# Performance work log

Measured on AMD Instinct MI355X. Metric: run time of the kernel, lower is better.

Reference implementation:

```python
import math
import jax, jax.numpy as jnp
from jax import lax
import numpy as np

D_MODEL = 1024
BATCH = 8
SEQ = 4096
DEPTH = 2
DEC_BATCH = 8
DEC_SEQ = 64

CHUNK = 64
N_META = 16
EPS = 1e-6
F32 = jnp.float32

SSD_HEADS = 8
SSD_HEAD_DIM = 64
SSD_INNER = SSD_HEADS * SSD_HEAD_DIM
SSD_GROUPS = 2
SSD_STATE = 128
SSD_CONV = 4
SSD_CONV_DIM = SSD_INNER + 2 * SSD_GROUPS * SSD_STATE
SSD_IN = SSD_INNER + SSD_CONV_DIM + SSD_HEADS

RW_HEADS = 8
RW_HEAD_DIM = 64
RW_DIM = RW_HEADS * RW_HEAD_DIM
RW_DECAY_LORA = 64
RW_A_LORA = 64
RW_GATE_LORA = 128
RW_IN = 3 * RW_DIM + RW_DECAY_LORA + RW_A_LORA + RW_GATE_LORA
RW_GN_EPS = 64e-5

HG_HEADS = 4
HG_KEY = 128
HG_VAL = 128
HG_KDIM = HG_HEADS * HG_KEY
HG_VDIM = HG_HEADS * HG_VAL
HG_IN = 2 * HG_KDIM + 2 * HG_VDIM

D_MIX = SSD_INNER + RW_DIM + HG_VDIM
N_IN = SSD_IN + RW_IN + HG_IN
D_FF = -(-8 * D_MODEL // (3 * 256)) * 256
EXP_CLAMP = 60.0


def _split(a, sizes):
    return jnp.split(a, np.cumsum(sizes)[:-1].tolist(), axis=-1)


def _rmsnorm(x, w):
    xf = x.astype(F32)
    y = xf * lax.rsqrt(jnp.mean(jnp.square(xf), -1, keepdims=True) + EPS)
    return (y * w.astype(F32)).astype(x.dtype)


def _group_rmsnorm(x, w, n_groups):
    shp = x.shape
    xf = x.astype(F32).reshape(shp[:-1] + (n_groups, shp[-1] // n_groups))
    y = xf * lax.rsqrt(jnp.mean(jnp.square(xf), -1, keepdims=True) + EPS)
    return y.reshape(shp) * w.astype(F32)


def _group_layernorm(x, w, b, n_groups, eps):
    shp = x.shape
    xf = x.astype(F32).reshape(shp[:-1] + (n_groups, shp[-1] // n_groups))
    mu = jnp.mean(xf, -1, keepdims=True)
    var = jnp.mean(jnp.square(xf - mu), -1, keepdims=True)
    y = (xf - mu) * lax.rsqrt(var + eps)
    return y.reshape(shp) * w.astype(F32) + b.astype(F32)


def _masked_exp(diff, mask):
    return jnp.where(mask, jnp.exp(jnp.where(mask, diff, 0.0)), 0.0)


def _causal_conv(u, buf, w, b):
    up = jnp.concatenate([buf.astype(u.dtype), u], axis=1)
    T = u.shape[1]
    y = sum(up[:, j:j + T] * w[j] for j in range(SSD_CONV)) + b
    return jax.nn.silu(y), up[:, -(SSD_CONV - 1):]


def _token_shift(u, prev, mu):
    shifted = jnp.concatenate([prev[:, None].astype(u.dtype), u[:, :-1]], axis=1)
    return u + (shifted - u) * mu, u[:, -1]


def _ssd_chunk_scan(x, loga, Bm, Cm, h0, chunk):
    b, T = x.shape[:2]
    n = T // chunk
    R = SSD_HEADS // SSD_GROUPS
    mask = jnp.tril(jnp.ones((chunk, chunk), bool))[None, :, :, None, None]

    def blocks(a):
        return jnp.moveaxis(a.astype(F32).reshape((b, n, chunk) + a.shape[2:]), 1, 0)

    def step(h, inp):
        xc, ac, bc, cc = inp
        xg = xc.reshape(b, chunk, SSD_GROUPS, R, SSD_HEAD_DIM)
        cum = jnp.cumsum(ac, axis=1).reshape(b, chunk, SSD_GROUPS, R)
        L = _masked_exp(cum[:, :, None] - cum[:, None], mask)
        cb = jnp.einsum('bign,bjgn->bijg', cc, bc)
        y = jnp.einsum('bijgr,bjgrp->bigrp', L * cb[..., None], xg)
        y = y + jnp.einsum('bign,bgrpn->bigrp', cc, h) * jnp.exp(cum)[..., None]
        h = h * jnp.exp(cum[:, -1])[..., None, None] + jnp.einsum(
            'bjgrp,bjgn->bgrpn', xg * jnp.exp(cum[:, -1:] - cum)[..., None], bc)
        return h, y

    hg0 = h0.astype(F32).reshape(b, SSD_GROUPS, R, SSD_HEAD_DIM, SSD_STATE)
    hT, ys = lax.scan(step, hg0, (blocks(x), blocks(loga), blocks(Bm), blocks(Cm)))
    y = jnp.moveaxis(ys, 0, 1).reshape(b, T, SSD_HEADS, SSD_HEAD_DIM)
    return y, hT.reshape(b, SSD_HEADS, SSD_HEAD_DIM, SSD_STATE)


def _gla_chunk_scan(q, k, v, logf, S0, chunk):
    b, T, H, K = q.shape
    n = T // chunk
    mask = jnp.tril(jnp.ones((chunk, chunk), bool))[None, :, :, None, None]

    def blocks(a):
        return jnp.moveaxis(a.astype(F32).reshape((b, n, chunk) + a.shape[2:]), 1, 0)

    def step(S, inp):
        qc, kc, vc, fc = inp
        cum = jnp.cumsum(fc, axis=1)
        dec = _masked_exp(cum[:, :, None] - cum[:, None], mask)
        A = jnp.einsum('bijhk,bjhk->bijh', dec * qc[:, :, None], kc)
        o = jnp.einsum('bijh,bjhv->bihv', A, vc) + jnp.einsum('bihk,bhkv->bihv', qc * jnp.exp(cum), S)
        S = S * jnp.exp(cum[:, -1])[..., None] + jnp.einsum(
            'bjhk,bjhv->bhkv', kc * jnp.exp(cum[:, -1:] - cum), vc)
        return S, o

    ST, os_ = lax.scan(step, S0.astype(F32), tuple(blocks(a) for a in (q, k, v, logf)))
    return jnp.moveaxis(os_, 0, 1).reshape(b, T, H, v.shape[-1]), ST


def _rwkv7_scan(r, w, k, v, a, bb, S0):
    def step(S, inp):
        rt, wt, kt, vt, at, bt = inp
        sa = jnp.einsum('bhvk,bhk->bhv', S, at)
        S = S * wt[:, :, None, :] + sa[..., None] * bt[:, :, None, :] + vt[..., None] * kt[:, :, None, :]
        return S, jnp.einsum('bhvk,bhk->bhv', S, rt)

    xs = tuple(jnp.moveaxis(t.astype(F32), 1, 0) for t in (r, w, k, v, a, bb))
    ST, outs = lax.scan(step, S0.astype(F32), xs)
    return jnp.moveaxis(outs, 0, 1), ST


def _run_segments(scan_fn, arrays, state, segs):
    outs, start = [], 0
    for length, chunk in segs:
        y, state = scan_fn(*[a[:, start:start + length] for a in arrays], state, chunk)
        outs.append(y)
        start += length
    return jnp.concatenate(outs, axis=1), state


def _lower_bounds(logits):
    s = jax.nn.softmax(logits.astype(F32), axis=0)
    return jnp.cumsum(s, axis=0) - s[0]


def _mixer(h, l, ssm0, conv0, rw0, shift0, hg0, segs, p):
    b, T, _ = h.shape
    proj = jnp.einsum('btd,dn->btn', h, p['w_in'][l])
    z, xbc, dt_raw, rw_in, hg_in = _split(proj, [SSD_INNER, SSD_CONV_DIM, SSD_HEADS, RW_IN, HG_IN])

    xbc, conv_new = _causal_conv(xbc, conv0, p['conv_w'][l], p['conv_b'][l])
    xs, Bm, Cm = _split(xbc.astype(F32), [SSD_INNER, SSD_GROUPS * SSD_STATE, SSD_GROUPS * SSD_STATE])
    dt = jax.nn.softplus(dt_raw.astype(F32) + p['dt_bias'][l])
    loga = -jnp.exp(p['a_log'][l].astype(F32)) * dt
    xh = xs.reshape(b, T, SSD_HEADS, SSD_HEAD_DIM)
    y_ssd, ssm_new = _run_segments(
        _ssd_chunk_scan,
        (xh * dt[..., None], loga, Bm.reshape(b, T, SSD_GROUPS, SSD_STATE), Cm.reshape(b, T, SSD_GROUPS, SSD_STATE)),
        ssm0, segs)
    y_ssd = (y_ssd + p['d_skip'][l][:, None] * xh).reshape(b, T, SSD_INNER)
    y_ssd = _group_rmsnorm(y_ssd * jax.nn.silu(z.astype(F32)), p['ssd_norm_w'][l], SSD_GROUPS)

    rw_in, shift_new = _token_shift(rw_in, shift0, p['rw_mu'][l])
    r, k, v, xw, xa, xg = _split(rw_in.astype(F32), [RW_DIM] * 3 + [RW_DECAY_LORA, RW_A_LORA, RW_GATE_LORA])
    logw = -jax.nn.softplus(-(p['rw_w0'][l] + jnp.tanh(xw) @ p['rw_w2'][l])) - 0.5
    decay = jnp.exp(-jnp.exp(logw))
    a = jax.nn.sigmoid(p['rw_a0'][l] + xa @ p['rw_a2'][l])
    g = jax.nn.sigmoid(xg) @ p['rw_g2'][l]
    heads = lambda t: t.reshape(b, T, RW_HEADS, RW_HEAD_DIM)
    kk = heads(k * p['rw_kk'][l])
    kk = kk * lax.rsqrt(jnp.sum(kk * kk, -1, keepdims=True) + 1e-12)
    k = k * (1.0 + (a - 1.0) * p['rw_ka'][l])
    rh, kh, vh, ah = heads(r), heads(k), heads(v), heads(a)
    o_rw, rw_new = _rwkv7_scan(rh, heads(decay), kh, vh, -kk, kk * ah, rw0)
    o_rw = _group_layernorm(o_rw.reshape(b, T, RW_DIM), p['rw_lnx_w'][l], p['rw_lnx_b'][l], RW_HEADS, RW_GN_EPS)
    bonus = jnp.sum(rh * kh * p['rw_rk'][l].reshape(RW_HEADS, RW_HEAD_DIM), -1, keepdims=True) * vh
    y_rw = (o_rw + bonus.reshape(b, T, RW_DIM)) * g

    q, fz, inp, gg = _split(hg_in.astype(F32), [HG_KDIM, HG_KDIM, HG_VDIM, HG_VDIM])
    lb = _lower_bounds(p['hg_lb_logits'])[l]
    logf = jax.nn.log_sigmoid(fz) + jnp.log1p(lb * jnp.exp(jnp.minimum(-fz, EXP_CLAMP)))
    kg = (1.0 - lb) * jax.nn.sigmoid(-fz)
    hk = lambda t: t.reshape(b, T, HG_HEADS, HG_KEY)
    o_hg, hg_new = _run_segments(
        _gla_chunk_scan, (hk(q), hk(kg), inp.reshape(b, T, HG_HEADS, HG_VAL), hk(logf)), hg0, segs)
    y_hg = _group_rmsnorm(o_hg.reshape(b, T, HG_VDIM), p['hg_norm_w'][l], HG_HEADS) * jax.nn.silu(gg)

    y = jnp.concatenate([y_ssd, y_rw, y_hg], axis=-1).astype(h.dtype)
    out = jnp.einsum('btm,md->btd', y, p['w_out'][l])
    dt_ = h.dtype
    return out, (ssm_new.astype(dt_), conv_new.astype(dt_), rw_new.astype(dt_),
                 shift_new.astype(dt_), hg_new.astype(dt_))


def _swiglu(h, wg, wu, wd):
    return (jax.nn.silu(h @ wg) * (h @ wu)) @ wd


def _trunk(x, states, segs, p):
    new = [[] for _ in range(5)]
    for l in range(DEPTH):
        st = [s[l] for s in states]
        m, ns = _mixer(_rmsnorm(x, p['norm1_w'][l]), l, *st, segs, p)
        x = x + m
        x = x + _swiglu(_rmsnorm(x, p['norm2_w'][l]), p['w_gate'][l], p['w_up'][l], p['w_down'][l])
        for lst, s in zip(new, ns):
            lst.append(s)
    return _rmsnorm(x, p['final_norm_w']), [jnp.stack(lst) for lst in new]


def setup_inputs(seed: int = 0) -> dict:
    k = jax.random.split(jax.random.key(seed), 40)

    def nrm(i, shape, scale):
        return jax.random.normal(k[i], shape, jnp.float32) * scale

    L = DEPTH
    dt0 = jnp.exp(jax.random.uniform(k[12], (L, SSD_HEADS), jnp.float32, math.log(1e-3), math.log(1e-1)))
    return {
        'x_prompt': nrm(0, (BATCH, SEQ, D_MODEL), 1.0),
        'x_sample': nrm(1, (DEC_BATCH, DEC_SEQ, D_MODEL), 1.0),
        'state_ssm': nrm(2, (L, DEC_BATCH, SSD_HEADS, SSD_HEAD_DIM, SSD_STATE), 0.1),
        'state_conv': nrm(3, (L, DEC_BATCH, SSD_CONV - 1, SSD_CONV_DIM), 1.0),
        'state_rwkv': nrm(4, (L, DEC_BATCH, RW_HEADS, RW_HEAD_DIM, RW_HEAD_DIM), 0.1),
        'state_shift': nrm(5, (L, DEC_BATCH, RW_IN), 1.0),
# ... rest of the reference not shown
```

## Files before the change

### kernel.hip

```cpp
#include <hip/hip_runtime.h>
#include <hip/hip_bf16.h>
#include <hip/hip_cooperative_groups.h>
#include <cstdio>
namespace cg = cooperative_groups;

#ifndef MEGA
#define MEGA 1
#endif

typedef unsigned short u16;
using bf16x8 = __attribute__((ext_vector_type(8))) short;
using f32x16 = __attribute__((ext_vector_type(16))) float;
using f32x4v = __attribute__((ext_vector_type(4))) float;

constexpr int DM = 1024;
constexpr int M_TOT = 33408;
constexpr int M_PROMPT = 32896;
constexpr int T_P = 4112;
constexpr int LDP = 5376;
constexpr int N_IN = 5384;
constexpr int D_FF = 2816;
constexpr int NBLK16 = M_TOT / 16;
constexpr int C_Z = 0, C_R = 512, C_GG = 1024, C_XBC = 1536, C_K = 2560, C_V = 3072, C_XW = 3584, C_XA = 3648,
              C_XG = 3712, C_Q = 3840, C_F = 4352, C_I = 4864;
constexpr long O_YP = 0, O_YS = 33554432, O_PSSM = 34078720, O_PCONV = 35127296, O_PRWKV = 35176448,
               O_PSHIFT = 35700736, O_PHGRN = 35729408, O_SSSM = 36777984, O_SCONV = 37826560,
               O_SRWKV = 37875712, O_SSHIFT = 38400000, O_SHGRN = 38428672;

constexpr long OFF_W1T = 0, OFF_WOT = 5505024, OFF_WGU = 7077888, OFF_WDT = 12845056, OFF_W2T = 15728640, OFF_A2T = 15761408, OFF_G2T = 15794176, WB_TOTAL = 15859712;
constexpr long FOFF_RS = 0, FOFF_DTRAW = 33408, FOFF_RKS = 300672, FB_TOTAL = 567936;
struct Params {
  const float *x_prompt, *x_sample, *state_ssm, *state_conv, *state_rwkv, *state_shift, *state_hgrn, *meta,
      *norm1_w, *w_in, *conv_w, *conv_b, *dt_bias, *a_log, *d_skip, *ssd_norm_w, *rw_mu, *rw_w0, *rw_w2, *rw_a0,
      *rw_a2, *rw_g2, *rw_kk, *rw_ka, *rw_rk, *rw_lnx_w, *rw_lnx_b, *hg_lb, *hg_norm_w, *w_out, *norm2_w, *w_gate,
      *w_up, *w_down, *final_w;
  float* out;
  u16 *XB, *PROJ, *WB, *BND, *BND2, *ORW, *RWX;
  float *FB;
  unsigned* bar;
};

__device__ __forceinline__ u16 f2bf(float f) {
  unsigned u = __float_as_uint(f);
  u += 0x7fffu + ((u >> 16) & 1u);
  return (u16)(u >> 16);
}
__device__ __forceinline__ float bf2f(u16 h) { return __uint_as_float(((unsigned)h) << 16); }
__device__ __forceinline__ float frcp_(float x) { return __builtin_amdgcn_rcpf(x); }
__device__ __forceinline__ float sigmoidf_(float x) { return frcp_(1.f + __expf(-x)); }
__device__ __forceinline__ float siluf_(float x) { return x * frcp_(1.f + __expf(-x)); }
__device__ __forceinline__ float softplusf_(float x) { return x > 20.f ? x : log1pf(__expf(x)); }

template <int CTRL>
__device__ __forceinline__ float dppf(float v) {
  return __int_as_float(__builtin_amdgcn_update_dpp(0, __float_as_int(v), CTRL, 0xF, 0xF, true));
}
__device__ __forceinline__ float sum16(float v) {
  v += dppf<0xB1>(v);
  v += dppf<0x4E>(v);
  v += dppf<0x141>(v);
  v += dppf<0x140>(v);
  return v;
}
__device__ __forceinline__ void sum16x2(float& a, float& b) {
  a += dppf<0xB1>(a); b += dppf<0xB1>(b);
  a += dppf<0x4E>(a); b += dppf<0x4E>(b);
  a += dppf<0x141>(a); b += dppf<0x141>(b);
  a += dppf<0x140>(a); b += dppf<0x140>(b);
}
__device__ __forceinline__ float sum64(float v) {
  v = sum16(v);
  v += __shfl_xor(v, 16);
  v += __shfl_xor(v, 32);
  return v;
}

#define NOPK(x) asm("" : "+v"(x))
__device__ __forceinline__ int opaque_tid() {
  int t = threadIdx.x;
  asm volatile("" : "+v"(t));
  return t;
}
__device__ __forceinline__ int opaque_s(int v) {
  asm volatile("" : "+s"(v));
  return v;
}
#define BID opaque_s((int)blockIdx.x)
#define NBLK opaque_s((int)gridDim.x)
__device__ __forceinline__ int seq_base(int s) { return s < 8 ? s * T_P : M_PROMPT + (s - 8) * 64; }
__device__ __forceinline__ int seq_len(int s) { return s < 8 ? T_P : 64; }

__device__ __forceinline__ void phase_embed(const Params& p) {
  const long n4 = (long)M_TOT * 256;
  for (long idx = (long)BID * 256 + threadIdx.x, st_ = (long)NBLK * 256; idx < n4; idx += st_) {
    int m = (int)(idx >> 8), c4 = ((int)idx & 255) * 4;
    const float* src;
    if (m < M_PROMPT) {
      int b = m / T_P, t = m - b * T_P;
      src = (t < 16) ? p.meta + (long)t * DM : p.x_prompt + ((long)b * 4096 + (t - 16)) * DM;
    } else {
      src = p.x_sample + (long)(m - M_PROMPT) * DM;
    }
    float4 v = *(const float4*)(src + c4);
    ushort4 o;
    o.x = f2bf(v.x); o.y = f2bf(v.y); o.z = f2bf(v.z); o.w = f2bf(v.w);
    *(ushort4*)(p.XB + (long)m * DM + c4) = o;
  }
}

template <bool HAS_SCALE>
__device__ __forceinline__ void conv_tile(const float* __restrict__ src, int ldsrc, int srccol0, const float* __restrict__ scale,
                          u16* __restrict__ dst, int K, int k0, int n0, float* tile  ) {
  const int tid = opaque_tid();
  __syncthreads();
  {
    int nn = tid & 63, kb = tid >> 6;
#pragma unroll
    for (int i = 0; i < 16; ++i) {
      int kk = kb + 4 * i;
      float v = src[(long)(k0 + kk) * ldsrc + srccol0 + nn];
      if (HAS_SCALE) v *= scale[k0 + kk];
      tile[kk * 65 + nn] = v;
    }
  }
  __syncthreads();
  {
    int nn = tid >> 2, kq = (tid & 3) * 16;
    u16* d = dst + (long)(n0 + nn) * K + k0 + kq;
#pragma unroll
    for (int j = 0; j < 16; j += 2) {
      unsigned w = f2bf(tile[(kq + j) * 65 + nn]) | ((unsigned)f2bf(tile[(kq + j + 1) * 65 + nn]) << 16);
      *(unsigned*)(d + j) = w;
    }
  }
}

__device__ __forceinline__ int w1_srccol(int n0) {
  if (n0 < 512) return n0;
  if (n0 < 1024) return n0 - 512 + 1544;
  if (n0 < 1536) return n0 - 1024 + 4872;
  if (n0 < 2560) return n0 - 1536 + 512;
  if (n0 < 3840) return n0 - 2560 + 2056;
  return n0 - 3840 + 3336;
}

constexpr int CV_W1 = 16 * 84, CV_WO = 24 * 16, CV_WGU = 16 * 88, CV_WD = 44 * 16;
constexpr int CV_LORA = 32;
constexpr int CV_TOTAL = CV_W1 + CV_WO + CV_WGU + CV_WD + CV_LORA;

__device__ __forceinline__ void phase_convert(const Params& p, int l, float* smem) {
  for (int u = BID, nb_ = NBLK; u < CV_TOTAL; u += nb_) {
    if (u < CV_W1) {
      int kt = u % 16, nt = u / 16;
      conv_tile<true>(p.w_in + (long)l * DM * N_IN, N_IN, w1_srccol(nt * 64), p.norm1_w + l * DM, (p.WB + OFF_W1T), 1024, kt * 64,
                nt * 64, smem);
    } else if (u < CV_W1 + CV_WO) {
      int v = u - CV_W1;
      int kt = v % 24, nt = v / 24;
      conv_tile<false>(p.w_out + (long)l * 1536 * DM, DM, nt * 64, nullptr, (p.WB + OFF_WOT), 1536, kt * 64, nt * 64, smem);
    } else if (u < CV_W1 + CV_WO + CV_WGU) {
      int v = u - CV_W1 - CV_WO;
      int kt = v % 16, nt = v / 16;
      const float* wg = p.w_gate + (long)l * DM * D_FF;
      const float* wu = p.w_up + (long)l * DM * D_FF;
      const float* sc = p.norm2_w + l * DM;
      const int tid = opaque_tid();
      __syncthreads();
      {
        int nn = tid & 63, kb = tid >> 6;
        const float* src = (nn < 32) ? wg : wu;
        int col = nt * 32 + (nn & 31);
#pragma unroll
        for (int i = 0; i < 16; ++i) {
          int kk = kb + 4 * i;
          smem[kk * 65 + nn] = src[(long)(kt * 64 + kk) * D_FF + col] * sc[kt * 64 + kk];
        }
      }
      __syncthreads();
      {
        int nn = tid >> 2, kq = (tid & 3) * 16;
        u16* d = (p.WB + OFF_WGU) + (long)(nt * 64 + nn) * 1024 + kt * 64 + kq;
#pragma unroll
        for (int j = 0; j < 16; j += 2) {
          unsigned w = f2bf(smem[(kq + j) * 65 + nn]) | ((unsigned)f2bf(smem[(kq + j + 1) * 65 + nn]) << 16);
          *(unsigned*)(d + j) = w;
        }
      }
    } else if (u >= CV_W1 + CV_WO + CV_WGU + CV_WD) {
      int v = u - (CV_W1 + CV_WO + CV_WGU + CV_WD);
      const int tid = opaque_tid();
#pragma unroll 4
      for (int i = 0; i < 16; ++i) {
        int e = v * 4096 + i * 256 + tid;
        if (e < 32768) {
          int n = e >> 6, k = e & 63;
          (p.WB + OFF_W2T)[e] = f2bf(p.rw_w2[(long)l * 64 * 512 + k * 512 + n]);
        } else if (e < 65536) {
          int e2 = e - 32768, n = e2 >> 6, k = e2 & 63;
          (p.WB + OFF_A2T)[e2] = f2bf(p.rw_a2[(long)l * 64 * 512 + k * 512 + n]);
        } else {
          int e2 = e - 65536, n = e2 >> 7, k = e2 & 127;
          (p.WB + OFF_G2T)[e2] = f2bf(p.rw_g2[(long)l * 128 * 512 + k * 512 + n]);
        }
      }
    } else {
      int v = u - CV_W1 - CV_WO - CV_WGU;
      int kt = v % 44, nt = v / 44;
      conv_tile<false>(p.w_down + (long)l * D_FF * DM, DM, nt * 64, nullptr, (p.WB + OFF_WDT), D_FF, kt * 64, nt * 64, smem);
    }
  }
}

template <bool WITH_DT>
__device__ __forceinline__ void phase_rowstat(const Params& p, int l, float* smem) {
  const int tid = opaque_tid(), lane = tid & 63, wid = tid >> 6;
  float* dtw = smem;
  if (WITH_DT) {
    __syncthreads();
    const float* w = p.w_in + (long)l * DM * N_IN + 1536;
    const float* nw = p.norm1_w + l * DM;
    for (int i = tid; i < 8192; i += 256) {
      int k = i >> 3, h = i & 7;
      dtw[i] = w[(long)k * N_IN + h] * nw[k];
    }
    __syncthreads();
  }
  for (int blk = BID, nb_ = NBLK; blk < NBLK16; blk += nb_) {
    for (int rr = wid; rr < 16; rr += 4) {
      int m = blk * 16 + rr;
      float ss = 0.f;
      float d[8];
#pragma unroll
      for (int h = 0; h < 8; ++h) d[h] = 0.f;
#pragma unroll 1
      for (int j = 0; j < 4; ++j) {
        int k0 = lane * 4 + 256 * j;
        uint2 raw = *(const uint2*)(p.XB + (long)m * DM + k0);
        float xs[4] = {bf2f((u16)(raw.x & 0xffff)), bf2f((u16)(raw.x >> 16)), bf2f((u16)(raw.y & 0xffff)),
                       bf2f((u16)(raw.y >> 16))};
#pragma unroll
        for (int e = 0; e < 4; ++e) {
          float x = xs[e];
          ss += x * x;
          if (WITH_DT) {
            float4 w0 = *(const float4*)(dtw + (k0 + e) * 8);
            float4 w1 = *(const float4*)(dtw + (k0 + e) * 8 + 4);
            d[0] += x * w0.x; d[1] += x * w0.y; d[2] += x * w0.z; d[3] += x * w0.w;
            d[4] += x * w1.x; d[5] += x * w1.y; d[6] += x * w1.z; d[7] += x * w1.w;
          }
        }
      }
      ss = sum64(ss);
      float rs = rsqrtf(ss * (1.f / 1024.f) + 1e-6f);
      if (WITH_DT) {
#pragma unroll
        for (int h = 0; h < 8; ++h) d[h] = sum64(d[h]);
        if (lane == 0) {
#pragma unroll
          for (int h = 0; h < 8; ++h) (p.FB + FOFF_DTRAW)[(long)m * 8 + h] = d[h] * rs;
        }
      }
      if (lane == 0) (p.FB + FOFF_RS)[m] = rs;
    }
  }
}

constexpr int G_BK = 32, G_LDS_ROW = 80;
constexpr int G_OPER_BYTES = 128 * G_LDS_ROW;
template <int MODE>
__device__ __forceinline__ void phase_gemm(const Params& p, const u16* __restrict__ A, int lda, const u16* __restrict__ Bt, int K,
                           int nN, char* smem) {
  const int tid = opaque_tid(), lane = tid & 63, wid = tid >> 6, wm = wid >> 1, wn = wid & 1;
  const int nM = M_TOT / 128;
  const int ntiles = nM * nN;
  const int nk = K / G_BK;
  const int lrow = tid >> 2, lkc = tid & 3;
  for (int tile = BID, nb_ = NBLK; tile < ntiles; tile += nb_) {
    constexpr int GM = 32;
    int grp = tile / (GM * nN);
    int first_m = grp * GM;
    int gsz = min(GM, nM - first_m);
    int rem = tile - grp * GM * nN;
    int pm = first_m + rem % gsz, pn = rem / gsz;
    const u16* gA = A + (long)(pm * 128 + lrow) * lda + lkc * 8;
    const u16* gB = Bt + (long)(pn * 128 + lrow) * K + lkc * 8;
    f32x16 acc[2][2];
#pragma unroll
    for (int i = 0; i < 2; ++i)
#pragma unroll
      for (int j = 0; j < 2; ++j)
#pragma unroll
        for (int r = 0; r < 16; ++r) acc[i][j][r] = 0.f;
    uint4 xa0, xa1, xb0, xb1, ya0, ya1, yb0, yb1;
#define G_LOAD(S, KT)                                                  \
  {                                                                    \
    S##a0 = *(const uint4*)(gA + (KT) * G_BK);                         \
    S##a1 = *(const uint4*)(gA + (long)64 * lda + (KT) * G_BK);        \
    S##b0 = *(const uint4*)(gB + (KT) * G_BK);                         \
    S##b1 = *(const uint4*)(gB + (long)64 * K + (KT) * G_BK);          \
  }
#define G_STORE(S, BUF)                                                \
  {                                                                    \
    char* dA = smem + (BUF) * 2 * G_OPER_BYTES;                        \
    char* dB = dA + G_OPER_BYTES;                                      \
    *(uint4*)(dA + lrow * G_LDS_ROW + lkc * 16) = S##a0;               \
    *(uint4*)(dA + (lrow + 64) * G_LDS_ROW + lkc * 16) = S##a1;        \
    *(uint4*)(dB + lrow * G_LDS_ROW + lkc * 16) = S##b0;               \
    *(uint4*)(dB + (lrow + 64) * G_LDS_ROW + lkc * 16) = S##b1;        \
  }
#define G_COMPUTE(BUF)                                                                           \
  {                                                                                              \
    const char* sA = smem + (BUF) * 2 * G_OPER_BYTES;                                            \
    const char* sB = sA + G_OPER_BYTES;                                                          \
    _Pragma("unroll") for (int ks = 0; ks < 2; ++ks) {                                           \
      bf16x8 af[2], bfr[2];                                                                      \
      const int koff = (ks * 16 + (lane >> 5) * 8) * 2;                                          \
      _Pragma("unroll") for (int i = 0; i < 2; ++i)                                              \
        af[i] = *(const bf16x8*)(sA + (wm * 64 + i * 32 + (lane & 31)) * G_LDS_ROW + koff);      \
      _Pragma("unroll") for (int j = 0; j < 2; ++j)                                              \
        bfr[j] = *(const bf16x8*)(sB + (wn * 64 + j * 32 + (lane & 31)) * G_LDS_ROW + koff);     \
      __builtin_amdgcn_s_setprio(1);                                                             \
      _Pragma("unroll") for (int i = 0; i < 2; ++i)                                              \
        _Pragma("unroll") for (int j = 0; j < 2; ++j)                                            \
          acc[i][j] = __builtin_amdgcn_mfma_f32_32x32x16_bf16(af[i], bfr[j], acc[i][j], 0, 0, 0); \
      __builtin_amdgcn_s_setprio(0);                                                             \
    }                                                                                            \
  }
    G_LOAD(x, 0);
    G_LOAD(y, 1);
    __builtin_amdgcn_sched_barrier(0);
    __syncthreads();
    G_STORE(x, 0);
    __syncthreads();
    for (int kt = 0; kt < nk; kt += 2) {
      if (kt + 2 < nk) G_LOAD(x, kt + 2);
      __builtin_amdgcn_sched_barrier(0);
      G_COMPUTE(0);
      __builtin_amdgcn_sched_barrier(0);
      G_STORE(y, 1);
      __syncthreads();
      if (kt + 3 < nk) G_LOAD(y, kt + 3);
      __builtin_amdgcn_sched_barrier(0);
      G_COMPUTE(1);
      __builtin_amdgcn_sched_barrier(0);
      if (kt + 2 < nk) G_STORE(x, 0);
      __syncthreads();
    }
#undef G_LOAD
#undef G_STORE
#undef G_COMPUTE
    const int colb = pn * 128 + wn * 64 + (lane & 31);
    const int rowb = pm * 128 + wm * 64 + 4 * (lane >> 5);
    if (MODE == 1) {
#pragma unroll
      for (int i = 0; i < 2; ++i)
#pragma unroll
        for (int r = 0; r < 16; ++r) {
          int row = rowb + i * 32 + (r & 3) + 8 * (r >> 2);
          float rs = (p.FB + FOFF_RS)[row];
#pragma unroll
          for (int j = 0; j < 2; ++j) {
            int col = colb + j * 32;
            u16 v = f2bf(acc[i][j][r] * rs);
            p.PROJ[(long)row * LDP + col] = v;
            if ((row & 15) == 15) {
              int jj = -1;
              if (col >= C_R && col < C_GG) jj = col - C_R;
              else if (col >= C_K && col < C_Q) jj = col - C_K + 512;
              if (jj >= 0) p.BND[(long)(row >> 4) * 1792 + jj] = v;
            }
            if ((row & 15) >= 13 && col >= C_XBC + 512 && col < C_XBC + 1024)
              p.BND2[((long)(row >> 4) * 3 + ((row & 15) - 13)) * 512 + (col - (C_XBC + 512))] = v;
          }
        }
    } else if (MODE == 2) {
#pragma unroll
      for (int i = 0; i < 2; ++i)
#pragma unroll
        for (int r = 0; r < 16; ++r) {
          int row = rowb + i * 32 + (r & 3) + 8 * (r >> 2);
#pragma unroll
          for (int j = 0; j < 2; ++j) {
            int col = colb + j * 32;
            u16* px = p.XB + (long)row * DM + col;
            *px = f2bf(bf2f(*px) + acc[i][j][r]);
          }
        }
    } else {
      const int cact = pn * 64 + wn * 32 + (lane & 31);
      u16* ACT = p.PROJ;
#pragma unroll
      for (int i = 0; i < 2; ++i)
#pragma unroll
        for (int r = 0; r < 16; ++r) {
          int row = rowb + i * 32 + (r & 3) + 8 * (r >> 2);
          float rs = (p.FB + FOFF_RS)[row];
          float g = acc[i][0][r] * rs, u = acc[i][1][r] * rs;
          ACT[(long)row * D_FF + cact] = f2bf(siluf_(g) * u);
        }
    }
  }
}

__device__ __forceinline__ void phase_pre(const Params& p, int l, float* smem) {
  const int tid = opaque_tid(), lane = tid & 63, wid = tid >> 6;
  u16* XWb = (u16*)smem;
  u16* XAb = (u16*)smem + 16 * 72;
  constexpr int LDW = 260;
  float* AW = smem + 1152;
  float* AA = smem + 1152 + 16 * LDW;
  const float* mu = p.rw_mu + l * 1792;
  for (int blk = BID, nb_ = NBLK; blk < NBLK16; blk += nb_) {
    const int m0 = blk * 16;
    int s, t0;
    if (m0 < M_PROMPT) { s = m0 / T_P; t0 = m0 - s * T_P; } else { s = 8 + (m0 - M_PROMPT) / 64; t0 = (m0 - M_PROMPT) & 63; }
    const bool first = (t0 == 0);
    auto prev_of = [&](int j) -> float {
      if (!first) return bf2f(p.BND[(long)(blk - 1) * 1792 + j]);
      if (s < 8) return 0.f;
      return p.state_shift[((long)l * 8 + (s - 8)) * 1792 + j];
    };
    __syncthreads();
    {
      int j = 1536 + tid;
      float mj = mu[j];
      float pv = prev_of(j);
      u16* col = p.PROJ + (long)m0 * LDP + C_XW + tid;
#pragma unroll
      for (int t = 0; t < 16; ++t) {
        float x = bf2f(col[(long)t * LDP]);
        float sh = x + (pv - x) * mj;
        pv = x;
        if (tid < 64) XWb[t * 72 + tid] = f2bf(tanhf(sh));
        else if (tid < 128) XAb[t * 72 + (tid - 64)] = f2bf(sh);
        else col[(long)t * LDP] = f2bf(sigmoidf_(sh));
      }
    }
    __syncthreads();
#pragma unroll 1
    for (int c = 0; c < 2; ++c) {
      const int ch = tid + 256 * c;
      const int head = wid + 4 * c;
      float aw[16], aa[16];
      {
        bf16x8 axw[2], axa[2];
#pragma unroll
        for (int ks = 0; ks < 2; ++ks) {
          axw[ks] = *(const bf16x8*)(XWb + (lane & 15) * 72 + ks * 32 + (lane >> 4) * 8);
          axa[ks] = *(const bf16x8*)(XAb + (lane & 15) * 72 + ks * 32 + (lane >> 4) * 8);
        }
#pragma unroll
        for (int nt = 0; nt < 4; ++nt) {
          const int ncol = (wid * 4 + nt) * 16 + (lane & 15);
          const int n = c * 256 + ncol;
          f32x4v accw = {0.f, 0.f, 0.f, 0.f}, acca = {0.f, 0.f, 0.f, 0.f};
#pragma unroll
          for (int ks = 0; ks < 2; ++ks) {
            bf16x8 bw = *(const bf16x8*)((p.WB + OFF_W2T) + n * 64 + ks * 32 + (lane >> 4) * 8);
            bf16x8 ba = *(const bf16x8*)((p.WB + OFF_A2T) + n * 64 + ks * 32 + (lane >> 4) * 8);
            accw = __builtin_amdgcn_mfma_f32_16x16x32_bf16(axw[ks], bw, accw, 0, 0, 0);
            acca = __builtin_amdgcn_mfma_f32_16x16x32_bf16(axa[ks], ba, acca, 0, 0, 0);
          }
#pragma unroll
          for (int r = 0; r < 4; ++r) {
            AW[((lane >> 4) * 4 + r) * LDW + ncol] = accw[r];
            AA[((lane >> 4) * 4 + r) * LDW + ncol] = acca[r];
          }
        }
        __syncthreads();
#pragma unroll
        for (int t = 0; t < 16; ++t) { aw[t] = AW[t * LDW + tid]; aa[t] = AA[t * LDW + tid]; }
        __syncthreads();
      }
      {
        float w0 = p.rw_w0[l * 512 + ch], a0 = p.rw_a0[l * 512 + ch];
#pragma unroll
        for (int t = 0; t < 16; ++t) {
          float lw = -softplusf_(-(w0 + aw[t])) - 0.5f;
          float u = -__expf(lw);
          p.RWX[(long)(m0 + t) * 1536 + ch] = f2bf(u);
          aa[t] = sigmoidf_(a0 + aa[t]);
        }
      }
      float rt[16];
      {
        float mj = mu[ch];
        float pv = prev_of(ch);
        u16* col = p.PROJ + (long)m0 * LDP + C_R + ch;
#pragma unroll
        for (int t = 0; t < 16; ++t) {
          float x = bf2f(col[(long)t * LDP]);
          rt[t] = x + (pv - x) * mj;
          pv = x;
        }
#pragma unroll
        for (int t = 0; t < 16; ++t) col[(long)t * LDP] = f2bf(rt[t]);
      }
      {
        float mj = mu[512 + ch];
        float pv = prev_of(512 + ch);
        float kkw = p.rw_kk[l * 512 + ch], kaw = p.rw_ka[l * 512 + ch], rkw = p.rw_rk[l * 512 + ch];
        u16* col = p.PROJ + (long)m0 * LDP + C_K + ch;
        float kt[16];
#pragma unroll
        for (int t = 0; t < 16; ++t) {
          float x = bf2f(col[(long)t * LDP]);
          kt[t] = x + (pv - x) * mj;
          pv = x;
        }
#pragma unroll
        for (int t = 0; t < 16; ++t) {
          float kkv = kt[t] * kkw;
          float ssq = sum64(kkv * kkv);
          float kk = kkv * rsqrtf(ssq + 1e-12f);
          float a = aa[t];
          float kp = kt[t] * (1.f + (a - 1.f) * kaw);
          float rks = sum64(rt[t] * kp * rkw);
          col[(long)t * LDP] = f2bf(kp);
          p.RWX[(long)(m0 + t) * 1536 + 512 + ch] = f2bf(kk);
          p.RWX[(long)(m0 + t) * 1536 + 1024 + ch] = f2bf(kk * a);
          if (lane == 0) (p.FB + FOFF_RKS)[(long)(m0 + t) * 8 + head] = rks;
        }
      }
      {
        float mj = mu[1024 + ch];
        float pv = prev_of(1024 + ch);
        u16* col = p.PROJ + (long)m0 * LDP + C_V + ch;
        float vt[16];
#pragma unroll
        for (int t = 0; t < 16; ++t) {
          float x = bf2f(col[(long)t * LDP]);
          vt[t] = x + (pv - x) * mj;
          pv = x;
        }
#pragma unroll
        for (int t = 0; t < 16; ++t) col[(long)t * LDP] = f2bf(vt[t]);
      }
    }
#pragma unroll 1
    for (int c = 0; c < 2; ++c) {
      const int cc = tid + 256 * c;
      const float* cw = p.conv_w + (long)l * 4096 + 512 + cc;
      const float w0 = cw[0], w1 = cw[1024], w2 = cw[2048], w3 = cw[3072];
      const float bb = p.conv_b[l * 1024 + 512 + cc];
      float u3, u2, u1;
      if (!first) {
        const u16* pb = p.BND2 + (long)(blk - 1) * 1536 + cc;
        u3 = bf2f(pb[0]); u2 = bf2f(pb[512]); u1 = bf2f(pb[1024]);
      } else if (s >= 8) {
        const float* sc = p.state_conv + ((long)l * 8 + (s - 8)) * 3072 + 512 + cc;
        u3 = sc[0]; u2 = sc[1024]; u1 = sc[2048];
      } else {
        u3 = 0.f; u2 = 0.f; u1 = 0.f;
      }
      u16* col = p.PROJ + (long)m0 * LDP + C_XBC + 512 + cc;
      float yv[16];
#pragma unroll
      for (int t = 0; t < 16; ++t) {
        float u0 = bf2f(col[(long)t * LDP]);
        yv[t] = siluf_(w0 * u3 + w1 * u2 + w2 * u1 + w3 * u0 + bb);
        u3 = u2; u2 = u1; u1 = u0;
      }
#pragma unroll
      for (int t = 0; t < 16; ++t) col[(long)t * LDP] = f2bf(yv[t]);
    }
    if (t0 + 16 == seq_len(s)) {
      float* o = p.out + (s < 8 ? O_PSHIFT + ((long)l * 8 + s) * 1792 : O_SSHIFT + ((long)l * 8 + (s - 8)) * 1792);
      for (int j = tid; j < 1792; j += 256) o[j] = bf2f(p.BND[(long)blk * 1792 + j]);
    }
  }
}

__device__ __forceinline__ void scan_rwkv(const Params& p, int l, int s, int h, int q, float* smem) {
  const int tid = opaque_tid(), lane = tid & 63, wid = tid >> 6;
  float* R_ = smem;
  float* W_ = smem + 1024;
  float* K_ = smem + 2048;
  float* A_ = smem + 3072;
  float* B_ = smem + 4096;
  float* V_ = smem + 5120;
  float* O_ = smem + 5376;
  const int rl = wid * 4 + (lane >> 4);
  const int row = q * 16 + rl;
  const int ksl = (lane & 15) * 4;
  const int base = seq_base(s), T = seq_len(s);
  float s0 = 0.f, s1 = 0.f, s2 = 0.f, s3 = 0.f;
  if (s >= 8) {
    const float* st = p.state_rwkv + (((long)l * 8 + (s - 8)) * 8 + h) * 4096 + row * 64 + ksl;
    float4 v = *(const float4*)st;
    s0 = v.x; s1 = v.y; s2 = v.z; s3 = v.w;
  }
  const int stt = tid >> 4, skq = (tid & 15) * 4;
  const int nblk = T / 16;
  ushort4 r4, k4, u4, a4, b4;
  u16 vv;
  {
    const long m = base + stt;
    const u16* pr = p.PROJ + m * LDP;
    const u16* px = p.RWX + m * 1536;
    r4 = *(const ushort4*)(pr + C_R + h * 64 + skq);
    k4 = *(const ushort4*)(pr + C_K + h * 64 + skq);
    u4 = *(const ushort4*)(px + h * 64 + skq);
    a4 = *(const ushort4*)(px + 512 + h * 64 + skq);
    b4 = *(const ushort4*)(px + 1024 + h * 64 + skq);
    vv = pr[C_V + h * 64 + q * 16 + (tid & 15)];
  }
  __syncthreads();
  float* TR_ = smem + 5376 + 512;
  const bool wr = (lane & 15) == 0;
  const int ooff = wr ? rl : (512 + lane);
  const int ostr = wr ? 16 : 0;
  for (int blk = 0; blk < nblk; ++blk) {
    const long m = base + blk * 16 + stt;
    float* Oc = O_ + (blk & 1) * 256;
    {
      *(float4*)(R_ + stt * 64 + skq) = make_float4(bf2f(r4.x), bf2f(r4.y), bf2f(r4.z), bf2f(r4.w));
      *(float4*)(K_ + stt * 64 + skq) = make_float4(bf2f(k4.x), bf2f(k4.y), bf2f(k4.z), bf2f(k4.w));
      *(float4*)(W_ + stt * 64 + skq) =
          make_float4(__expf(bf2f(u4.x)), __expf(bf2f(u4.y)), __expf(bf2f(u4.z)), __expf(bf2f(u4.w)));
      *(float4*)(A_ + stt * 64 + skq) = make_float4(-bf2f(a4.x), -bf2f(a4.y), -bf2f(a4.z), -bf2f(a4.w));
      *(float4*)(B_ + stt * 64 + skq) = make_float4(bf2f(b4.x), bf2f(b4.y), bf2f(b4.z), bf2f(b4.w));
      V_[stt * 16 + (tid & 15)] = bf2f(vv);
    }
    __syncthreads();
    if (blk > 0)
      p.ORW[(m - 16) * 512 + h * 64 + q * 16 + (tid & 15)] = f2bf(O_[((blk - 1) & 1) * 256 + stt * 16 + (tid & 15)]);
    if (blk + 1 < nblk) {
      const u16* pr = p.PROJ + (m + 16) * LDP;
      const u16* px = p.RWX + (m + 16) * 1536;
      r4 = *(const ushort4*)(pr + C_R + h * 64 + skq);
      k4 = *(const ushort4*)(pr + C_K + h * 64 + skq);
      u4 = *(const ushort4*)(px + h * 64 + skq);
      a4 = *(const ushort4*)(px + 512 + h * 64 + skq);
      b4 = *(const ushort4*)(px + 1024 + h * 64 + skq);
      vv = pr[C_V + h * 64 + q * 16 + (tid & 15)];
    }
    __builtin_amdgcn_sched_barrier(0);
    {
      float4 a = *(const float4*)(A_ + ksl), w = *(const float4*)(W_ + ksl), b = *(const float4*)(B_ + ksl);
      float4 k = *(const float4*)(K_ + ksl), r = *(const float4*)(R_ + ksl);
      float v = V_[rl];
      float opart = 0.f;
#pragma unroll
      for (int tt = 0; tt < 16; ++tt) {
        float4 an, wn, bn, kn, rn;
        float vn;
        if (tt + 1 < 16) {
          an = *(const float4*)(A_ + (tt + 1) * 64 + ksl); wn = *(const float4*)(W_ + (tt + 1) * 64 + ksl);
          bn = *(const float4*)(B_ + (tt + 1) * 64 + ksl); kn = *(const float4*)(K_ + (tt + 1) * 64 + ksl);
          rn = *(const float4*)(R_ + (tt + 1) * 64 + ksl); vn = V_[(tt + 1) * 16 + rl];
// ... 237 lines not shown
        float y = cx0 * xr[0] + cx1 * xr[1] + cx2 * xr[2] + cx3 * xr[3] + cxb;
        X_[stt * 16 + (tid & 15)] = siluf_(y);
      }
      if (tid < 16) {
        float dtv = softplusf_(dtr + dtb);
        DT_[tid] = dtv;
        DE_[tid] = __expf(-aexp * dtv);
      }
    }
    __syncthreads();
    if (blk > 0) {
      u16* pz = p.PROJ + (m0 - 16 + stt) * LDP + C_Z + h * 64 + q * 16 + (tid & 15);
      *pz = f2bf(O_[((blk - 1) & 1) * 256 + stt * 16 + (tid & 15)] * siluf_(bf2f(zp)));
    }
    if (blk + 1 < nblk) SSD_LOAD(m0 + 16);
    __builtin_amdgcn_sched_barrier(0);
    {
      float4 b0 = *(const float4*)(B_ + ksl4), b1 = *(const float4*)(B_ + 64 + ksl4);
      float4 c0 = *(const float4*)(C_ + ksl4), c1 = *(const float4*)(C_ + 64 + ksl4);
      float xv = X_[rl], dt = DT_[0], de = DE_[0];
      float yprev = 0.f, xvprev = 0.f;
#pragma unroll
      for (int tt = 0; tt < 16; ++tt) {
        float4 b0n, b1n, c0n, c1n;
        float xvn, dtn, den;
        if (tt + 1 < 16) {
          const int o_ = (tt + 1) * 128;
          b0n = *(const float4*)(B_ + o_ + ksl4); b1n = *(const float4*)(B_ + o_ + 64 + ksl4);
          c0n = *(const float4*)(C_ + o_ + ksl4); c1n = *(const float4*)(C_ + o_ + 64 + ksl4);
          xvn = X_[(tt + 1) * 16 + rl]; dtn = DT_[tt + 1]; den = DE_[tt + 1];
        }
        __builtin_amdgcn_sched_barrier(0);
        const float xd = xv * dt;
        st[0] = fmaf(st[0], de, xd * b0.x); NOPK(st[0]);
        st[1] = fmaf(st[1], de, xd * b0.y); NOPK(st[1]);
        st[2] = fmaf(st[2], de, xd * b0.z); NOPK(st[2]);
        st[3] = fmaf(st[3], de, xd * b0.w); NOPK(st[3]);
        st[4] = fmaf(st[4], de, xd * b1.x); NOPK(st[4]);
        st[5] = fmaf(st[5], de, xd * b1.y); NOPK(st[5]);
        st[6] = fmaf(st[6], de, xd * b1.z); NOPK(st[6]);
        st[7] = fmaf(st[7], de, xd * b1.w); NOPK(st[7]);
        float acc0 = fmaf(st[0], c0.x, fmaf(st[1], c0.y, fmaf(st[2], c0.z, st[3] * c0.w)));
        float acc1 = fmaf(st[4], c1.x, fmaf(st[5], c1.y, fmaf(st[6], c1.z, st[7] * c1.w)));
        float y = acc0 + acc1;
        if (tt & 1) { sum16x2(yprev, y); Oc[ooff + (tt - 1) * ostr] = yprev + dsk * xvprev; Oc[ooff + tt * ostr] = y + dsk * xv; }
        else { yprev = y; xvprev = xv; }
        __builtin_amdgcn_sched_barrier(0);
        if (tt + 1 < 16) { b0 = b0n; b1 = b1n; c0 = c0n; c1 = c1n; xv = xvn; dt = dtn; de = den; }
      }
    }
    __builtin_amdgcn_sched_barrier(0);
    __syncthreads();
  }
  {
    const long m0 = base + (nblk - 1) * 16;
    u16* pz = p.PROJ + (m0 + stt) * LDP + C_Z + h * 64 + q * 16 + (tid & 15);
    *pz = f2bf(O_[((nblk - 1) & 1) * 256 + stt * 16 + (tid & 15)] * siluf_(bf2f(zc)));
  }
  __syncthreads();
#undef SSD_LOAD
  {
    float* o = p.out + (s < 8 ? O_PSSM + (((long)l * 8 + s) * 8 + h) * 8192
                              : O_SSSM + (((long)l * 8 + (s - 8)) * 8 + h) * 8192);
    *(float4*)(o + row * 128 + ksl4) = make_float4(st[0], st[1], st[2], st[3]);
    *(float4*)(o + row * 128 + 64 + ksl4) = make_float4(st[4], st[5], st[6], st[7]);
  }
  if (h == 0 && q == 0) {
    float* o = p.out + (s < 8 ? O_PCONV + ((long)l * 8 + s) * 3072 : O_SCONV + ((long)l * 8 + (s - 8)) * 3072);
    const long lastblk = (long)(base + T) / 16 - 1;
    for (int i = tid; i < 3072; i += 256) {
      int r = i >> 10, c = i & 1023;
      o[i] = (c < 512) ? bf2f(p.PROJ[(long)(base + T - 3 + r) * LDP + C_XBC + c])
                       : bf2f(p.BND2[(lastblk * 3 + r) * 512 + (c - 512)]);
    }
  }
}

__device__ __forceinline__ void phase_scan(const Params& p, int l, float* smem) {
  for (int u = BID, nb_ = NBLK; u < 1536; u += nb_) {
    int sample = u >= 768;
    int v = sample ? u - 768 : u;
    int type = v % 3, w = v / 3;
    if (type == 0) {
      int q = w & 3, h = (w >> 2) & 7, b = w >> 5;
      scan_rwkv(p, l, b + 8 * sample, h, q, smem);
    } else if (type == 1) {
      int q = w & 7, h = (w >> 3) & 3, b = w >> 5;
      scan_hgrn(p, l, b + 8 * sample, h, q, smem);
    } else {
      int q = w & 3, h = (w >> 2) & 7, b = w >> 5;
      scan_ssd(p, l, b + 8 * sample, h, q, smem);
    }
  }
}

__device__ __forceinline__ void phase_post(const Params& p, int l, float* smem) {
  const int tid = opaque_tid(), lane = tid & 63, wid = tid >> 6;
  float* RED = smem;
  constexpr int LDG = 516;
  float* GA = smem + 256;
  for (int blk = BID, nb_ = NBLK; blk < NBLK16; blk += nb_) {
    const long m0 = (long)blk * 16;
    __syncthreads();
    {
      bf16x8 ag[4];
      const u16* arow = p.PROJ + (m0 + (lane & 15)) * LDP + C_XG + (lane >> 4) * 8;
#pragma unroll
      for (int ks = 0; ks < 4; ++ks) ag[ks] = *(const bf16x8*)(arow + ks * 32);
#pragma unroll
      for (int nt = 0; nt < 8; ++nt) {
        const int n = (wid * 8 + nt) * 16 + (lane & 15);
        f32x4v acc = {0.f, 0.f, 0.f, 0.f};
#pragma unroll
        for (int ks = 0; ks < 4; ++ks) {
          bf16x8 bg = *(const bf16x8*)((p.WB + OFF_G2T) + n * 128 + ks * 32 + (lane >> 4) * 8);
          acc = __builtin_amdgcn_mfma_f32_16x16x32_bf16(ag[ks], bg, acc, 0, 0, 0);
        }
#pragma unroll
        for (int r = 0; r < 4; ++r) GA[((lane >> 4) * 4 + r) * LDG + n] = acc[r];
      }
    }
#pragma unroll 1
    for (int c = 0; c < 2; ++c) {
      const int ch = tid + 256 * c, head = wid + 4 * c;
      float ys[16], oh[16];
#pragma unroll
      for (int t = 0; t < 16; ++t) {
        ys[t] = bf2f(p.PROJ[(m0 + t) * LDP + C_Z + ch]);
        oh[t] = bf2f(p.PROJ[(m0 + t) * LDP + C_I + ch]);
      }
#pragma unroll
      for (int t = 0; t < 16; ++t) {
        float a0 = sum64(ys[t] * ys[t]);
        float b0 = sum64(oh[t] * oh[t]);
        if (lane == 0) *(float2*)(RED + (wid * 16 + t) * 2) = make_float2(a0, b0);
      }
      __syncthreads();
      {
        const float nw0 = p.ssd_norm_w[l * 512 + ch];
        const float hw0 = p.hg_norm_w[l * 512 + ch];
        const int pw = (wid >> 1) * 2;
#pragma unroll
        for (int t = 0; t < 16; ++t) {
          float2 r0 = *(const float2*)(RED + (0 * 16 + t) * 2), r1 = *(const float2*)(RED + (1 * 16 + t) * 2);
          float2 r2 = *(const float2*)(RED + (2 * 16 + t) * 2), r3 = *(const float2*)(RED + (3 * 16 + t) * 2);
          float g0 = r0.x + r1.x + r2.x + r3.x;
          float2 pa = *(const float2*)(RED + (pw * 16 + t) * 2), pb = *(const float2*)(RED + ((pw + 1) * 16 + t) * 2);
          float h0 = pa.y + pb.y;
          u16* rowp = p.PROJ + (m0 + t) * LDP;
          rowp[C_Z + ch] = f2bf(ys[t] * rsqrtf(g0 * (1.f / 256.f) + 1e-6f) * nw0);
          float gg0 = bf2f(rowp[C_GG + ch]);
          rowp[C_GG + ch] = f2bf(oh[t] * rsqrtf(h0 * (1.f / 128.f) + 1e-6f) * hw0 * siluf_(gg0));
        }
      }
      {
        float lw = p.rw_lnx_w[l * 512 + ch], lbv = p.rw_lnx_b[l * 512 + ch];
#pragma unroll
        for (int t = 0; t < 16; ++t) {
          float o = bf2f(p.ORW[(m0 + t) * 512 + ch]);
          float mean = sum64(o) * (1.f / 64.f);
          float d = o - mean;
          float var = sum64(d * d) * (1.f / 64.f);
          float ln = d * rsqrtf(var + 64e-5f) * lw + lbv;
          float v = bf2f(p.PROJ[(m0 + t) * LDP + C_V + ch]);
          float bonus = (p.FB + FOFF_RKS)[(m0 + t) * 8 + head] * v;
          p.PROJ[(m0 + t) * LDP + C_R + ch] = f2bf((ln + bonus) * GA[t * LDG + ch]);
        }
      }
      __syncthreads();
    }
  }
}

__device__ __forceinline__ void phase_final(const Params& p) {
  const int tid = opaque_tid(), lane = tid & 63, wid = tid >> 6;
  for (int m = BID * 4 + wid, nb_ = NBLK; m < M_TOT; m += nb_ * 4) {
    float* dst;
    if (m < M_PROMPT) {
      int b = m / T_P, t = m - b * T_P;
      if (t < 16) continue;
      dst = p.out + O_YP + ((long)b * 4096 + (t - 16)) * DM;
    } else {
      dst = p.out + O_YS + (long)(m - M_PROMPT) * DM;
    }
    float x[16];
    float ss = 0.f;
#pragma unroll
    for (int j = 0; j < 2; ++j) {
      uint4 raw = *(const uint4*)(p.XB + (long)m * DM + lane * 8 + 512 * j);
      unsigned wv[4] = {raw.x, raw.y, raw.z, raw.w};
#pragma unroll
      for (int e = 0; e < 8; ++e) {
        x[j * 8 + e] = bf2f((u16)((wv[e >> 1] >> ((e & 1) * 16)) & 0xffff));
        ss += x[j * 8 + e] * x[j * 8 + e];
      }
    }
    ss = sum64(ss);
    float rs = rsqrtf(ss * (1.f / 1024.f) + 1e-6f);
#pragma unroll
    for (int j = 0; j < 2; ++j) {
      int k0 = lane * 8 + 512 * j;
      float4 w0 = *(const float4*)(p.final_w + k0), w1 = *(const float4*)(p.final_w + k0 + 4);
      *(float4*)(dst + k0) = make_float4(x[j * 8 + 0] * rs * w0.x, x[j * 8 + 1] * rs * w0.y, x[j * 8 + 2] * rs * w0.z,
                                         x[j * 8 + 3] * rs * w0.w);
      *(float4*)(dst + k0 + 4) = make_float4(x[j * 8 + 4] * rs * w1.x, x[j * 8 + 5] * rs * w1.y,
                                             x[j * 8 + 6] * rs * w1.z, x[j * 8 + 7] * rs * w1.w);
    }
  }
}


#define XB_TMO      128
#define XB_XCNT(j)  (256  + 64 * (j))
#define XB_XSUB(j)  (1280 + 64 * (j))
#define XB_XGEN(j)  (2304 + 64 * (j))
#define XB_TOP      3328
#define XB_TOPGEN   3392
#define XCD_BAR_WORDS 3456
#define XB_SPIN_CAP (1u << 22)
__device__ __forceinline__ unsigned xb_ld(unsigned* p) { return __hip_atomic_load(p, __ATOMIC_RELAXED, __HIP_MEMORY_SCOPE_AGENT); }
__device__ __forceinline__ unsigned xb_add(unsigned* p, unsigned v) { return __hip_atomic_fetch_add(p, v, __ATOMIC_RELAXED, __HIP_MEMORY_SCOPE_AGENT); }
__device__ __forceinline__ unsigned xb_xcc_id() { return (unsigned)__builtin_amdgcn_s_getreg((3 << 11) | 20) & 0xFu; }
#define XB_SPIN(cond, bar) do { unsigned _sp = 0; while (cond) { __builtin_amdgcn_s_sleep(1); \
    if ((++_sp & 255u) == 0u) { if (xb_ld(&(bar)[XB_TMO])) break; if (_sp > XB_SPIN_CAP) { atomicAdd(&(bar)[XB_TMO], 1u); break; } } } } while (0)

__device__ __forceinline__ void xcd_barrier_post(unsigned* bar) {
  if (threadIdx.x == 0) (void)xb_add(&bar[XB_XCNT(xb_xcc_id())], 1u);
}
__device__ __forceinline__ void xcd_barrier_complete(unsigned* bar, unsigned x, unsigned& nloc, unsigned& nx) {
  const unsigned G = gridDim.x;
  unsigned sum, cnt, mine, sp = 0u;
  for (;;) {
    sum = 0u; cnt = 0u; mine = 0u;
#pragma unroll
    for (unsigned j = 0; j < 16; ++j) { const unsigned c = xb_ld(&bar[XB_XCNT(j)]); sum += c; cnt += (c > 0u) ? 1u : 0u; mine = (j == x) ? c : mine; }
    if (sum == G) break;
    __builtin_amdgcn_s_sleep(1);
    if ((++sp & 255u) == 0u) { if (xb_ld(&bar[XB_TMO])) break; if (sp > XB_SPIN_CAP) { atomicAdd(&bar[XB_TMO], 1u); break; } }
  }
  nloc = mine > 0u ? mine : 1u; nx = cnt > 0u ? cnt : 1u;
}
__device__ __forceinline__ void xcd_barrier(unsigned* bar, volatile unsigned* st) {
  asm volatile("s_waitcnt vmcnt(0)" ::: "memory");
  __syncthreads();
  if (threadIdx.x == 0) {
    __builtin_amdgcn_s_waitcnt(0);
    const unsigned x = xb_xcc_id();
    unsigned nloc = st[0], nx = st[1];
    if (nloc == 0u) { xcd_barrier_complete(bar, x, nloc, nx); st[0] = nloc; st[1] = nx; }
    const unsigned old = xb_add(&bar[XB_XSUB(x)], 1u);
    const unsigned gen = old / nloc;
    if (old + 1u == (gen + 1u) * nloc) {
      __builtin_amdgcn_fence(__ATOMIC_RELEASE, "agent");
      asm volatile("s_waitcnt vmcnt(0)" ::: "memory");
      const unsigned og = xb_add(&bar[XB_TOP], 1u);
      const unsigned tg = og / nx;
      if (og + 1u == (tg + 1u) * nx) xb_add(&bar[XB_TOPGEN], 1u);
      else XB_SPIN(xb_ld(&bar[XB_TOPGEN]) == tg, bar);
      __builtin_amdgcn_fence(__ATOMIC_ACQUIRE, "agent");
      xb_add(&bar[XB_XGEN(x)], 1u);
      asm volatile("s_waitcnt vmcnt(0)" ::: "memory");
    } else {
      XB_SPIN(xb_ld(&bar[XB_XGEN(x)]) == gen, bar);
      __builtin_amdgcn_fence(__ATOMIC_ACQUIRE, "agent");
      asm volatile("s_waitcnt vmcnt(0)" ::: "memory");
    }
  }
  __syncthreads();
}

constexpr int SMEM_BYTES = 40960;
__device__ __forceinline__ void run_phase(const Params& p, int ph, char* smem) {
  if (ph == 0) { phase_embed(p); return; }
  if (ph == 19) { phase_final(p); return; }
  int l = (ph - 1) / 9, s = (ph - 1) % 9;
  float* fs = (float*)smem;
  switch (s) {
    case 0: phase_convert(p, l, fs); phase_rowstat<true>(p, l, fs); break;
    case 1: phase_gemm<1>(p, p.XB, DM, (p.WB + OFF_W1T), 1024, LDP / 128, smem); break;
    case 2: phase_pre(p, l, fs); break;
    case 3: phase_scan(p, l, fs); break;
    case 4: phase_post(p, l, fs); break;
    case 5: phase_gemm<2>(p, p.PROJ, LDP, (p.WB + OFF_WOT), 1536, 8, smem); break;
    case 6: phase_rowstat<false>(p, l, fs); break;
    case 7: phase_gemm<3>(p, p.XB, DM, (p.WB + OFF_WGU), 1024, 44, smem); break;
    case 8: phase_gemm<2>(p, p.PROJ, D_FF, (p.WB + OFF_WDT), D_FF, 8, smem); break;
  }
}
constexpr int N_PHASES = 20;

#if MEGA
__global__ void __launch_bounds__(256, 3) k_mega(Params p) {
  __shared__ __attribute__((aligned(16))) char smem[SMEM_BYTES];
  __shared__ uint4 xb_words;
  if (threadIdx.x == 0) { xb_words = make_uint4(0u, 0u, 0u, 0u); }
  __syncthreads();
  cg::grid_group grid = cg::this_grid();
  float* fs = (float*)smem;
  volatile unsigned* xst = (volatile unsigned*)&xb_words;
  xcd_barrier_post(p.bar);
  phase_embed(p);
  grid.sync();
#define GSYNC() do { unsigned* b_ = p.bar; asm volatile("" : "+s"(b_)); xcd_barrier(b_, xst); } while (0)
#pragma unroll 1
  for (int l0 = 0; l0 < 2; ++l0) {
    int l = opaque_s(l0);
    phase_convert(p, l, fs);
    phase_rowstat<true>(p, l, fs);
    GSYNC();
    l = opaque_s(l);
    phase_gemm<1>(p, p.XB, DM, (p.WB + OFF_W1T), 1024, LDP / 128, smem);
    GSYNC();
    l = opaque_s(l);
    phase_pre(p, l, fs);
    GSYNC();
    l = opaque_s(l);
    phase_scan(p, l, fs);
    GSYNC();
    l = opaque_s(l);
    phase_post(p, l, fs);
    GSYNC();
    l = opaque_s(l);
    phase_gemm<2>(p, p.PROJ, LDP, (p.WB + OFF_WOT), 1536, 8, smem);
    GSYNC();
    l = opaque_s(l);
    phase_rowstat<false>(p, l, fs);
    GSYNC();
    l = opaque_s(l);
    phase_gemm<3>(p, p.XB, DM, (p.WB + OFF_WGU), 1024, 44, smem);
    GSYNC();
    l = opaque_s(l);
    phase_gemm<2>(p, p.PROJ, D_FF, (p.WB + OFF_WDT), D_FF, 8, smem);
    GSYNC();
  }
  phase_final(p);
}
#else
template <int PH>
__global__ void __launch_bounds__(256, 3) k_phase(Params p) {
  __shared__ __attribute__((aligned(16))) char smem[SMEM_BYTES];
  run_phase(p, PH, smem);
}
template <int PH>
static void launch_all(const Params& p, int grid, hipStream_t stream) {
  hipLaunchKernelGGL(k_phase<PH>, dim3(grid), dim3(256), 0, stream, p);
  if constexpr (PH + 1 < N_PHASES) launch_all<PH + 1>(p, grid, stream);
}
#endif

extern "C" void kernel_launch(void* const* d_in, const int* in_sizes, int n_in, void* d_out, int out_size, void* d_ws,
                              size_t ws_size, hipStream_t stream) {
  Params p{};
  const float** pf = (const float**)&p;
  for (int i = 0; i < 35; ++i) pf[i] = (const float*)d_in[i];
  p.out = (float*)d_out;
  char* ws = (char*)d_ws;
  size_t off = 0;
  auto take = [&](size_t bytes) { char* r = ws + off; off += (bytes + 255) & ~(size_t)255; return r; };
  p.XB = (u16*)take((size_t)M_TOT * DM * 2);
  p.PROJ = (u16*)take((size_t)M_TOT * LDP * 2);
  p.WB = (u16*)take((size_t)WB_TOTAL * 2);
  p.BND = (u16*)take((size_t)NBLK16 * 1792 * 2);
  p.BND2 = (u16*)take((size_t)NBLK16 * 3 * 512 * 2);
  p.ORW = (u16*)take((size_t)M_TOT * 512 * 2);
  p.FB = (float*)take((size_t)FB_TOTAL * 4);
  p.bar = (unsigned*)take((size_t)XCD_BAR_WORDS * 4);
  p.RWX = (u16*)d_out;
  if (off > ws_size) fprintf(stderr, "workspace too small: need %zu have %zu\n", off, ws_size);
#if MEGA
  static int grid_blocks = 0;
  if (!grid_blocks) {
    int dev = 0, cus = 0, per_cu = 0;
    hipGetDevice(&dev);
    hipDeviceGetAttribute(&cus, hipDeviceAttributeMultiprocessorCount, dev);
    hipOccupancyMaxActiveBlocksPerMultiprocessor(&per_cu, k_mega, 256, 0);
    if (per_cu > 3) per_cu = 3;
    grid_blocks = cus * per_cu;
  }
  hipMemsetAsync(p.bar, 0, (size_t)XCD_BAR_WORDS * 4, stream);
  void* args[] = {&p};
  hipError_t e = hipLaunchCooperativeKernel((void*)k_mega, dim3(grid_blocks), dim3(256), args, 0, stream);
  if (e != hipSuccess) fprintf(stderr, "cooperative launch failed: %s (grid %d)\n", hipGetErrorString(e), grid_blocks);
#else
  launch_all<0>(p, 768, stream);
#endif
}
```

Baseline: 7.652 ms.

## Deepen GEMM global-load prefetch to three register stages and unroll layer loop

The GEMM main loop now keeps three register staging sets (x, y, z) instead of two, so global loads run three k-tiles ahead. Each step stores the next tile to the other LDS buffer before computing, with one barrier per k-step instead of two per pair. The two-layer loop in the megakernel is also manually unrolled into two straight-line copies. This is meant to hide global memory latency better, at the cost of more VGPRs, which may hurt occupancy at launch bounds of three waves, plus larger code size.

```diff
diff --git a/kernel.hip b/kernel.hip
--- a/kernel.hip
+++ b/kernel.hip
@@ -291,7 +291,7 @@
       for (int j = 0; j < 2; ++j)
 #pragma unroll
         for (int r = 0; r < 16; ++r) acc[i][j][r] = 0.f;
-    uint4 xa0, xa1, xb0, xb1, ya0, ya1, yb0, yb1;
+    uint4 xa0, xa1, xb0, xb1, ya0, ya1, yb0, yb1, za0, za1, zb0, zb1;
 #define G_LOAD(S, KT)                                                  \
   {                                                                    \
     S##a0 = *(const uint4*)(gA + (KT) * G_BK);                         \
@@ -328,24 +328,29 @@
   }
     G_LOAD(x, 0);
     G_LOAD(y, 1);
+    G_LOAD(z, 2);
     __builtin_amdgcn_sched_barrier(0);
     __syncthreads();
     G_STORE(x, 0);
     __syncthreads();
-    for (int kt = 0; kt < nk; kt += 2) {
-      if (kt + 2 < nk) G_LOAD(x, kt + 2);
-      __builtin_amdgcn_sched_barrier(0);
-      G_COMPUTE(0);
-      __builtin_amdgcn_sched_barrier(0);
-      G_STORE(y, 1);
-      __syncthreads();
-      if (kt + 3 < nk) G_LOAD(y, kt + 3);
-      __builtin_amdgcn_sched_barrier(0);
-      G_COMPUTE(1);
-      __builtin_amdgcn_sched_barrier(0);
-      if (kt + 2 < nk) G_STORE(x, 0);
-      __syncthreads();
-    }
+#define G_STEP(T, SNEXT, SFREE, BUF)                          \
+    if ((T) < nk) {                                           \
+      if ((T) + 1 < nk) G_STORE(SNEXT, (BUF) ^ 1);            \
+      if ((T) + 3 < nk) G_LOAD(SFREE, (T) + 3);               \
+      __builtin_amdgcn_sched_barrier(0);                      \
+      G_COMPUTE(BUF);                                         \
+      __builtin_amdgcn_sched_barrier(0);                      \
+      __syncthreads();                                        \
+    }
+    for (int kt = 0; kt < nk; kt += 6) {
+      G_STEP(kt + 0, y, x, 0);
+      G_STEP(kt + 1, z, y, 1);
+      G_STEP(kt + 2, x, z, 0);
+      G_STEP(kt + 3, y, x, 1);
+      G_STEP(kt + 4, z, y, 0);
+      G_STEP(kt + 5, x, z, 1);
+    }
+#undef G_STEP
 #undef G_LOAD
 #undef G_STORE
 #undef G_COMPUTE
@@ -1189,9 +1194,40 @@
   phase_embed(p);
   grid.sync();
 #define GSYNC() do { unsigned* b_ = p.bar; asm volatile("" : "+s"(b_)); xcd_barrier(b_, xst); } while (0)
-#pragma unroll 1
-  for (int l0 = 0; l0 < 2; ++l0) {
-    int l = opaque_s(l0);
+  {
+    const int L0_ = 0;
+    int l = opaque_s(L0_);
+    phase_convert(p, l, fs);
+    phase_rowstat<true>(p, l, fs);
+    GSYNC();
+    l = opaque_s(l);
+    phase_gemm<1>(p, p.XB, DM, (p.WB + OFF_W1T), 1024, LDP / 128, smem);
+    GSYNC();
+    l = opaque_s(l);
+    phase_pre(p, l, fs);
+    GSYNC();
+    l = opaque_s(l);
+    phase_scan(p, l, fs);
+    GSYNC();
+    l = opaque_s(l);
+    phase_post(p, l, fs);
+    GSYNC();
+    l = opaque_s(l);
+    phase_gemm<2>(p, p.PROJ, LDP, (p.WB + OFF_WOT), 1536, 8, smem);
+    GSYNC();
+    l = opaque_s(l);
+    phase_rowstat<false>(p, l, fs);
+    GSYNC();
+    l = opaque_s(l);
+    phase_gemm<3>(p, p.XB, DM, (p.WB + OFF_WGU), 1024, 44, smem);
+    GSYNC();
+    l = opaque_s(l);
+    phase_gemm<2>(p, p.PROJ, D_FF, (p.WB + OFF_WDT), D_FF, 8, smem);
+    GSYNC();
+  }
+  {
+    const int L0_ = 1;
+    int l = opaque_s(L0_);
     phase_convert(p, l, fs);
     phase_rowstat<true>(p, l, fs);
     GSYNC();
```

After: 7.598 ms. Within noise of the previous version (-0.7%).
